# Kernel optimization log

Hardware: AMD Instinct MI355X
Metric: run time of the kernel (lower is better)

The kernel has to match this reference:

```python
import jax, jax.numpy as jnp
from jax import lax
import numpy as np

D_MODEL = 1024
BATCH = 8
SEQ = 4096
DEPTH = 2

ATTN_HEADS = 8
HEAD_DIM = 64
KV_GROUPS = 2
HEADS_PER_GROUP = ATTN_HEADS // KV_GROUPS
ATTN_DIM = ATTN_HEADS * HEAD_DIM
KV_DIM = KV_GROUPS * HEAD_DIM
N_NSA_BRANCHES = 3
CMP_BLOCK = 32
CMP_STRIDE = 16
CMP_HIDDEN = 2 * HEAD_DIM
SLC_BLOCK = 64
N_SELECT = 16
WINDOW = 512
Q_BLOCK = 64
FORCE_BONUS = 1000.0
RWKV_HEADS = 8
RWKV_HEAD_DIM = 64
RWKV_DIM = RWKV_HEADS * RWKV_HEAD_DIM
W_LORA = 64
A_LORA = 64
G_LORA = 128
RWKV_MIX_DIM = 3 * RWKV_DIM + W_LORA + A_LORA + G_LORA
N_BRANCHES = 2
D_FF = 4 * D_MODEL
NSA_DIM = ATTN_DIM + 6 * KV_DIM + N_NSA_BRANCHES * ATTN_HEADS
PROJ_DIM = NSA_DIM + RWKV_MIX_DIM + N_BRANCHES * D_MODEL
RMS_EPS = 1e-6
GN_EPS = 64e-5
NEG_INF = -1e30


def rms_norm(x, gain):
    xf = x.astype(jnp.float32)
    y = xf * lax.rsqrt(jnp.mean(xf * xf, axis=-1, keepdims=True) + RMS_EPS)
    return (y * gain.astype(jnp.float32)).astype(x.dtype)


def masked_softmax(s, mask):
    s = jnp.where(mask, s.astype(jnp.float32), NEG_INF)
    return jax.nn.softmax(s, axis=-1) * mask


def compress_blocks(kv, pos, w1, w2):
    S = kv.shape[2]
    n_cmp = (S - CMP_BLOCK) // CMP_STRIDE + 1
    idx = (jnp.arange(n_cmp) * CMP_STRIDE)[:, None] + jnp.arange(CMP_BLOCK)[None, :]
    blocks = kv[:, :, idx] + pos
    flat = blocks.reshape(blocks.shape[:3] + (CMP_BLOCK * HEAD_DIM,))
    return jax.nn.gelu(flat @ w1) @ w2


def nsa_attention(q, kc, vc, ks, vs, kw, vw, gates, q_gain, k_gain, cmp_pos, cmp_w1, cmp_w2):
    B, S, _ = q.shape
    dt = q.dtype
    scale = HEAD_DIM ** -0.5
    qh = rms_norm(q.reshape(B, S, KV_GROUPS, HEADS_PER_GROUP, HEAD_DIM), q_gain)
    qh = qh.transpose(0, 2, 3, 1, 4)
    heads = lambda t: t.reshape(B, S, KV_GROUPS, HEAD_DIM).transpose(0, 2, 1, 3)
    k_cmp = rms_norm(compress_blocks(heads(kc), cmp_pos[0], cmp_w1[0], cmp_w2[0]), k_gain[0])
    v_cmp = compress_blocks(heads(vc), cmp_pos[1], cmp_w1[1], cmp_w2[1])
    k_slc = rms_norm(heads(ks), k_gain[1])
    v_slc = heads(vs)
    k_win = rms_norm(heads(kw), k_gain[2])
    v_win = heads(vw)

    n_cmp = k_cmp.shape[2]
    n_slc = S // SLC_BLOCK
    k_sel = min(N_SELECT, n_slc)
    cmp_start = jnp.arange(n_cmp) * CMP_STRIDE
    cmp_end = cmp_start + CMP_BLOCK - 1
    slc_start = jnp.arange(n_slc) * SLC_BLOCK
    overlap = ((cmp_start[:, None] <= slc_start[None, :] + SLC_BLOCK - 1)
               & (cmp_end[:, None] >= slc_start[None, :])).astype(jnp.float32)
    k_slc_b = k_slc.reshape(B, KV_GROUPS, n_slc, SLC_BLOCK, HEAD_DIM)
    v_slc_b = v_slc.reshape(B, KV_GROUPS, n_slc, SLC_BLOCK, HEAD_DIM)
    pad = ((0, 0), (0, 0), (WINDOW, 0), (0, 0))
    k_win_p = jnp.pad(k_win, pad)
    v_win_p = jnp.pad(v_win, pad)
    b_ix = jnp.arange(B)[:, None, None, None]
    g_ix = jnp.arange(KV_GROUPS)[None, :, None, None]
    blk_ids = jnp.arange(n_slc)

    def block(qb):
        t0 = qb * Q_BLOCK
        tpos = t0 + jnp.arange(Q_BLOCK)
        qblk = lax.dynamic_slice_in_dim(qh, t0, Q_BLOCK, axis=3)
        cmask = cmp_end[None, :] <= tpos[:, None]
        p_c = masked_softmax(jnp.einsum('bghtd,bgnd->bghtn', qblk, k_cmp) * scale, cmask)
        o_c = jnp.einsum('bghtn,bgnd->bghtd', p_c.astype(dt), v_cmp)
        imp = jnp.einsum('bghtn,nj->bgtj', p_c, overlap)
        cur = tpos // SLC_BLOCK
        forced = ((blk_ids[None, :] == 0) | (blk_ids[None, :] == cur[:, None])
                  | (blk_ids[None, :] == cur[:, None] - 1))
        causal_blk = slc_start[None, :] <= tpos[:, None]
        imp = jnp.where(causal_blk, imp + jnp.where(forced, FORCE_BONUS, 0.0), -1.0)
        _, idx = lax.top_k(imp, k_sel)
        kg = k_slc_b[b_ix, g_ix, idx]
        vg = v_slc_b[b_ix, g_ix, idx]
        tok = idx[..., None] * SLC_BLOCK + jnp.arange(SLC_BLOCK)
        smask = (tok <= tpos[None, None, :, None, None]).reshape(B, KV_GROUPS, 1, Q_BLOCK, k_sel * SLC_BLOCK)
        s_s = jnp.einsum('bghtd,bgtkpd->bghtkp', qblk, kg) * scale
        p_s = masked_softmax(s_s.reshape(B, KV_GROUPS, HEADS_PER_GROUP, Q_BLOCK, k_sel * SLC_BLOCK), smask)
        p_s = p_s.reshape(B, KV_GROUPS, HEADS_PER_GROUP, Q_BLOCK, k_sel, SLC_BLOCK).astype(dt)
        o_s = jnp.einsum('bghtkp,bgtkpd->bghtd', p_s, vg)
        kwin = lax.dynamic_slice_in_dim(k_win_p, t0, Q_BLOCK + WINDOW, axis=2)
        vwin = lax.dynamic_slice_in_dim(v_win_p, t0, Q_BLOCK + WINDOW, axis=2)
        kpos = t0 - WINDOW + jnp.arange(Q_BLOCK + WINDOW)
        diff = tpos[:, None] - kpos[None, :]
        wmask = (kpos[None, :] >= 0) & (diff >= 0) & (diff < WINDOW)
        p_w = masked_softmax(jnp.einsum('bghtd,bgsd->bghts', qblk, kwin) * scale, wmask)
        o_w = jnp.einsum('bghts,bgsd->bghtd', p_w.astype(dt), vwin)
        return jnp.stack([o_c, o_s, o_w], axis=-2)

    out = lax.map(block, jnp.arange(S // Q_BLOCK))
    out = out.transpose(1, 0, 4, 2, 3, 5, 6).reshape(B, S, ATTN_HEADS, N_NSA_BRANCHES, HEAD_DIM)
    g = jax.nn.sigmoid(gates.reshape(B, S, ATTN_HEADS, N_NSA_BRANCHES))
    return jnp.einsum('bshcd,bshc->bshd', out, g).reshape(B, S, ATTN_DIM)


def rwkv7_time_mix(p, mu, w0, w_lora_up, a0, a_lora_up, g_lora_up, k_k, k_a, r_k, ln_w, ln_b):
    B, S, _ = p.shape
    f32 = jnp.float32
    dt = p.dtype
    shifted = jnp.pad(p, ((0, 0), (1, 0), (0, 0)))[:, :-1]
    p = p + (shifted - p) * mu
    splits = np.cumsum((RWKV_DIM, RWKV_DIM, RWKV_DIM, W_LORA, A_LORA)).tolist()
    r, k, v, wl, al, gl = jnp.split(p, splits, axis=-1)
    w = -jax.nn.softplus(-(w0 + jnp.tanh(wl) @ w_lora_up)) - 0.5
    decay = jnp.exp(-jnp.exp(w.astype(f32)))
    a = jax.nn.sigmoid(a0 + al @ a_lora_up)
    g = jax.nn.sigmoid(gl) @ g_lora_up
    hd = lambda t: t.reshape(B, S, RWKV_HEADS, RWKV_HEAD_DIM).astype(f32)
    kk = hd(k * k_k)
    kk = kk * lax.rsqrt(jnp.maximum(jnp.sum(kk * kk, axis=-1, keepdims=True), 1e-24))
    k = k * (1.0 + (a - 1.0) * k_a)
    rh, wh, kh, vh, ah = hd(r), hd(decay), hd(k), hd(v), hd(a)

    def step(state, inp):
        r_t, w_t, k_t, v_t, kk_t, a_t = inp
        sa = jnp.einsum('bhvk,bhk->bhv', state, -kk_t)
        state = (state * w_t[:, :, None, :] + sa[..., None] * (kk_t * a_t)[:, :, None, :]
                 + v_t[..., None] * k_t[:, :, None, :])
        return state, jnp.einsum('bhvk,bhk->bhv', state, r_t)

    tm = lambda t: jnp.moveaxis(t, 1, 0)
    state0 = jnp.zeros((B, RWKV_HEADS, RWKV_HEAD_DIM, RWKV_HEAD_DIM), f32)
    _, y = lax.scan(step, state0, (tm(rh), tm(wh), tm(kh), tm(vh), tm(kk), tm(ah)))
    y = jnp.moveaxis(y, 0, 1)
    mean = jnp.mean(y, axis=-1, keepdims=True)
    var = jnp.mean(jnp.square(y - mean), axis=-1, keepdims=True)
    y = ((y - mean) * lax.rsqrt(var + GN_EPS)).reshape(B, S, RWKV_DIM) * ln_w + ln_b
    bonus = jnp.sum(rh * kh * r_k, axis=-1, keepdims=True) * vh
    y = (y + bonus.reshape(B, S, RWKV_DIM)) * g
    return y.astype(dt)


def setup_inputs(seed: int = 0) -> dict:
    key = jax.random.key(seed)
    ks = jax.random.split(key, 32)
    f32 = jnp.float32
    nrm = lambda k, shape, s: jax.random.normal(k, shape, f32) * s
    L = DEPTH
    ramp = jnp.arange(RWKV_DIM, dtype=f32) / (RWKV_DIM - 1)
    return {
        "x": nrm(ks[0], (BATCH, SEQ, D_MODEL), 1.0),
        "mix_norm": 1.0 + nrm(ks[1], (L, D_MODEL), 0.02),
        "w_in": nrm(ks[2], (L, D_MODEL, PROJ_DIM), D_MODEL ** -0.5),
        "q_gain": 1.0 + nrm(ks[3], (L, HEAD_DIM), 0.02),
        "k_gain": 1.0 + nrm(ks[4], (L, N_NSA_BRANCHES, HEAD_DIM), 0.02),
        "cmp_pos": nrm(ks[5], (L, 2, CMP_BLOCK, HEAD_DIM), 0.1),
        "cmp_w1": nrm(ks[6], (L, 2, CMP_BLOCK * HEAD_DIM, CMP_HIDDEN), (CMP_BLOCK * HEAD_DIM) ** -0.5),
        "cmp_w2": nrm(ks[7], (L, 2, CMP_HIDDEN, HEAD_DIM), CMP_HIDDEN ** -0.5),
        "w_attn_branch": nrm(ks[8], (L, ATTN_DIM, D_MODEL), ATTN_DIM ** -0.5),
        "tok_mix": jax.random.uniform(ks[9], (L, RWKV_MIX_DIM), f32),
        "w0": -6.0 + 5.0 * ramp ** 0.9 + nrm(ks[10], (L, RWKV_DIM), 0.1),
        "w_lora_up": nrm(ks[11], (L, W_LORA, RWKV_DIM), 0.5 * W_LORA ** -0.5),
        "a0": nrm(ks[12], (L, RWKV_DIM), 0.1),
        "a_lora_up": nrm(ks[13], (L, A_LORA, RWKV_DIM), A_LORA ** -0.5),
        "g_lora_up": nrm(ks[14], (L, G_LORA, RWKV_DIM), G_LORA ** -0.5),
        "k_k": 0.85 + nrm(ks[15], (L, RWKV_DIM), 0.02),
        "k_a": 1.0 + nrm(ks[16], (L, RWKV_DIM), 0.02),
        "r_k": nrm(ks[17], (L, RWKV_HEADS, RWKV_HEAD_DIM), 0.1),
        "ln_x_w": 1.0 + nrm(ks[18], (L, RWKV_DIM), 0.02),
        "ln_x_b": nrm(ks[19], (L, RWKV_DIM), 0.02),
        "w_rwkv_branch": nrm(ks[20], (L, RWKV_DIM, D_MODEL), RWKV_DIM ** -0.5),
        "w_out": nrm(ks[21], (L, D_MODEL, D_MODEL), D_MODEL ** -0.5),
        "ffn_norm": 1.0 + nrm(ks[22], (L, D_MODEL), 0.02),
        "w_ffn_up": nrm(ks[23], (L, D_MODEL, D_FF), D_MODEL ** -0.5),
# ... rest of the reference not shown
```

## Files before the change

kernel.hip:

```cpp
#include <hip/hip_runtime.h>
#include <hip/hip_cooperative_groups.h>
#include <cstdio>
#include <cstdint>
namespace cg = cooperative_groups;
namespace pg8 {
#define PG8_LAS __attribute__((address_space(3)))
typedef unsigned short bf16_t;
typedef short bf16x8 __attribute__((ext_vector_type(8)));
typedef float f32x4 __attribute__((ext_vector_type(4)));
typedef unsigned u32x4 __attribute__((ext_vector_type(4)));
constexpr int BM = 256, BK = 64, HALF = 128, HTB = HALF * BK * 2  , STAGE_BYTES = 8 * HTB, NXCD = 8, WGM = 8;

__host__ __device__ __forceinline__ int lds_byte(int r, int c) { const int st = (r >> 4) * 2 + (c >> 5), rr = r & 15, cc = c & 31, ob = rr * 64 + cc * 2; return st * 1024 + (ob ^ (((ob >> 9) & 1) << 5)); }
__host__ __device__ __forceinline__ void stage_rc(int b, int& R, int& C) { const int st = b / 1024, sb = b % 1024, swz = sb ^ (((sb >> 9) & 1) << 5); R = (st >> 1) * 16 + swz / 64; C = (st & 1) * 32 + (swz % 64) / 2; }
__host__ __device__ __forceinline__ int perm32(int rho) { const int n = rho >> 4, i = rho & 15; return 8 * (i >> 2) + 4 * n + (i & 3); }

struct Unit { int pm, pn; };
struct Gemm { const bf16_t* A; const bf16_t* Bt; int M, N, K, lda; };

struct StaticOrder {
    int nM, nN, nwg, G, c;
    __host__ __device__ void init(int M, int N, int G_, int c_) { nM = M / BM; nN = N / BM; nwg = nM * nN; G = G_; c = c_; }
    __host__ __device__ bool next(int i, Unit& u) const {
        const long L = (long)i * G + c; if (L >= nwg) return false;
// ... 138 lines not shown
typedef __bf16 bf2_t __attribute__((ext_vector_type(2)));

DI int otid() { int t = threadIdx.x; asm volatile("" : "+v"(t)); return t; }
DI unsigned pk2(float a, float b) { f32x2 v = {a, b}; bf2_t r = __builtin_convertvector(v, bf2_t); return __builtin_bit_cast(unsigned, r); }
DI float bflo(unsigned w) { return __uint_as_float(w << 16); }
DI float bfhi(unsigned w) { return __uint_as_float(w & 0xffff0000u); }
DI float bf1(bf16_t h) { return __uint_as_float(((unsigned)h) << 16); }
DI bf16_t tobf(float x) { return (bf16_t)(pk2(x, 0.f) & 0xffffu); }
DI float sigm(float x) { return __builtin_amdgcn_rcpf(1.f + __expf(-x)); }
DI float tanh_fast(float x) { return 1.f - 2.f * __builtin_amdgcn_rcpf(1.f + __expf(2.f * x)); }
DI void unpack8(const u32x4 w, float* f) { f[0] = bflo(w.x); f[1] = bfhi(w.x); f[2] = bflo(w.y); f[3] = bfhi(w.y); f[4] = bflo(w.z); f[5] = bfhi(w.z); f[6] = bflo(w.w); f[7] = bfhi(w.w); }
DI u32x4 pack8(const float* f) { u32x4 w; w.x = pk2(f[0], f[1]); w.y = pk2(f[2], f[3]); w.z = pk2(f[4], f[5]); w.w = pk2(f[6], f[7]); return w; }
template <int CTRL> DI float dpp_add(float x) { return x + __builtin_bit_cast(float, __builtin_amdgcn_update_dpp(0, __builtin_bit_cast(int, x), CTRL, 0xf, 0xf, true)); }
DI float red4(float x) { x = dpp_add<0xB1>(x); x = dpp_add<0x4E>(x); return x; }
DI float red8(float x) { x = red4(x); x = dpp_add<0x141>(x); return x; }
DI float red16(float x) { x = red8(x); x = dpp_add<0x140>(x); return x; }
DI float wave_sum(float v) {
#pragma unroll
    for (int o = 1; o < 64; o <<= 1) v += __shfl_xor(v, o);
    return v;
}
#define MFMA16(a, b, c) __builtin_amdgcn_mfma_f32_16x16x32_bf16((a), (b), (c), 0, 0, 0)
#define MFMA32(a, b, c) __builtin_amdgcn_mfma_f32_32x32x16_bf16((a), (b), (c), 0, 0, 0)

constexpr int M_TOK = 32768, DM = 1024, SEQ = 4096;
constexpr int PP = 3096;
constexpr int NPROJ = 5144, NPROJ_P = 5376;
constexpr int C_Q = 0, C_KC = 512, C_VC = 640, C_KS = 768, C_VS = 896, C_KW = 1024, C_VW = 1152, C_NG = 1280, C_R = 1304, C_K = 1816, C_V = 2328,
              C_WL = 2840, C_AL = 2904, C_GL = 2968, C_GA = 3096;
constexpr size_t MiB = 1u << 20;
constexpr size_t WS_BIASP = 0, WS_KCN = 64 * 1024, WS_VCT = WS_KCN + 512 * 1024, WS_SS = 2 * MiB, WS_BAR = 3 * MiB;
constexpr size_t WS_W = 4 * MiB, WS_PROJ = 36 * MiB, WS_GATE = 230 * MiB, WS_PREP = 294 * MiB, WS_VST = 486 * MiB, WS_VWT = 494 * MiB, WS_H = 36 * MiB;
constexpr size_t WS_U = WS_PREP, WS_MERGED = WS_PREP, WS_HN = WS_PREP + 64 * MiB;
constexpr size_t W_IN = 0, W_A = 5505024, W_B = 6029312, W_OUT = 6553600, W_UP = 7602176, W_DOWN = 11796480, W_WL = 15990784, W_AL = 16023552, W_GL = 16056320,
                 W_C1 = 16121856, W_C2 = 16646144;
constexpr int LDS_BYTES = 155648;

struct Args { const float* in[25]; float* out; unsigned char* ws; int ph_lo, ph_hi; };
enum { I_X = 0, I_MIXNORM, I_WIN, I_QGAIN, I_KGAIN, I_CMPPOS, I_CMPW1, I_CMPW2, I_WATTN, I_TOKMIX, I_W0, I_WLORA, I_A0, I_ALORA, I_GLORA, I_KK, I_KA, I_RK, I_LNW, I_LNB,
       I_WRWKV, I_WOUT, I_FFNNORM, I_WUP, I_WDOWN };

#define XB_TMO      128
#define XB_XCNT(j)  (256  + 64 * (j))
#define XB_XSUB(j)  (1280 + 64 * (j))
#define XB_XGEN(j)  (2304 + 64 * (j))
#define XB_TOP      3328
#define XB_TOPGEN   3392
#define XCD_BAR_WORDS 3456
#define XB_SPIN_CAP (1u << 18)

__device__ __forceinline__ unsigned xb_ld(unsigned* p)              { return __hip_atomic_load(p, __ATOMIC_RELAXED, __HIP_MEMORY_SCOPE_AGENT); }
__device__ __forceinline__ unsigned xb_add(unsigned* p, unsigned v) { return __hip_atomic_fetch_add(p, v, __ATOMIC_RELAXED, __HIP_MEMORY_SCOPE_AGENT); }
__device__ __forceinline__ unsigned xb_xcc_id() { return (unsigned)__builtin_amdgcn_s_getreg((3 << 11) | 20) & 0xFu; }
#define XB_SPIN(cond, bar) do { unsigned _sp = 0; while (cond) { __builtin_amdgcn_s_sleep(1); \
    if ((++_sp & 255u) == 0u) { if (xb_ld(&(bar)[XB_TMO])) break; if (_sp > XB_SPIN_CAP) { atomicAdd(&(bar)[XB_TMO], 1u); break; } } } } while (0)

struct XcdBarrier {
    unsigned* bar; unsigned x;
    volatile LAS unsigned* st;
};

__device__ __forceinline__ XcdBarrier xcd_barrier_post(unsigned* bar, volatile LAS unsigned* st) {
    XcdBarrier b; b.bar = bar; b.x = xb_xcc_id(); b.st = st;
    if (threadIdx.x == 0) (void)xb_add(&bar[XB_XCNT(b.x)], 1u);
    return b;
}
// ... 49 lines not shown
#pragma unroll
        for (int ai = 0; ai < 2; ++ai)
#pragma unroll
            for (int m = 0; m < 4; ++m) {
                const size_t row = (size_t)(row0 + ai * HALF + m * 16);
                const float rs = ss ? rsqrtf(ss[row] * (1.f / 1024.f) + 1e-6f) : 1.f;
#pragma unroll
                for (int bj = 0; bj < 2; ++bj) {
                    const int col = col0 + bj * HALF;
                    f32x4 v0 = acc[ai][bj][m][0] * rs, v1 = acc[ai][bj][m][1] * rs;
                    if (col < C_GA) {
                        if (col >= C_NG && col < C_R) {
#pragma unroll
                            for (int e = 0; e < 4; ++e) { v0[e] = sigm(v0[e]); v1[e] = sigm(v1[e]); }
                        }
                        ::u32x4 w; w.x = cvt_pk_bf16(v0[0], v0[1]); w.y = cvt_pk_bf16(v0[2], v0[3]); w.z = cvt_pk_bf16(v1[0], v1[1]); w.w = cvt_pk_bf16(v1[2], v1[3]);
                        *(::u32x4*)(P + row * PP + col) = w;
                    } else if (col < NPROJ) {
                        unsigned q[8];
#pragma unroll
                        for (int e = 0; e < 4; ++e) { q[e] = (unsigned)__builtin_rintf(sigm(v0[e]) * 255.f); q[4 + e] = (unsigned)__builtin_rintf(sigm(v1[e]) * 255.f); }
                        ::u32x2 w; w.x = q[0] | (q[1] << 8) | (q[2] << 16) | (q[3] << 24); w.y = q[4] | (q[5] << 8) | (q[6] << 16) | (q[7] << 24);
                        *(::u32x2*)(G + row * 2048 + (col - C_GA)) = w;
                    }
                }
            }
    }
};
template <bool SECOND> struct EpiMerge {
    static constexpr bool PERM = true, AFTER_DRAIN = false;
    bf16_t* O; const uint8_t* G;
    __device__ __forceinline__ void operator()(const f32x4 (&acc)[2][2][4][2], const Unit& u, int wr, int wc, int fr, int fq) const {
        const int row0 = u.pm * BM + wr * 64 + fr, col0 = u.pn * BM + wc * 32 + 8 * fq;
        ::u32x2 cg[2]; ::u32x4 ct[2];
#pragma unroll
        for (int bj = 0; bj < 2; ++bj) { cg[bj] = *(const ::u32x2*)(G + (size_t)row0 * 2048 + (SECOND ? 1024 : 0) + col0 + bj * HALF); if (SECOND) ct[bj] = *(const ::u32x4*)(O + (size_t)row0 * 1024 + col0 + bj * HALF); }
#pragma unroll
        for (int it = 0; it < 8; ++it) {
            const int ai = it >> 2, m = it & 3;
            const size_t row = (size_t)(row0 + ai * HALF + m * 16);
            ::u32x2 ng[2]; ::u32x4 nt[2];
            if (it + 1 < 8) {
                const size_t row2 = (size_t)(row0 + ((it + 1) >> 2) * HALF + ((it + 1) & 3) * 16);
#pragma unroll
                for (int bj = 0; bj < 2; ++bj) { ng[bj] = *(const ::u32x2*)(G + row2 * 2048 + (SECOND ? 1024 : 0) + col0 + bj * HALF); if (SECOND) nt[bj] = *(const ::u32x4*)(O + row2 * 1024 + col0 + bj * HALF); }
            }
#pragma unroll
            for (int bj = 0; bj < 2; ++bj) {
                const ::u32x2 gq = cg[bj];
                float v[8];
#pragma unroll
                for (int e = 0; e < 4; ++e) { v[e] = acc[ai][bj][m][0][e] * ((float)((gq.x >> (8 * e)) & 255u) * (1.f / 255.f)); v[4 + e] = acc[ai][bj][m][1][e] * ((float)((gq.y >> (8 * e)) & 255u) * (1.f / 255.f)); }
                if (SECOND) { float tf[8]; unpack8(ct[bj], tf);
#pragma unroll
                    for (int e = 0; e < 8; ++e) v[e] += tf[e]; }
                *(::u32x4*)(O + row * 1024 + col0 + bj * HALF) = pack8(v);
            }
            asm volatile("" ::: "memory");
            if (it + 1 < 8) {
#pragma unroll
                for (int bj = 0; bj < 2; ++bj) { cg[bj] = ng[bj]; if (SECOND) ct[bj] = nt[bj]; }
            }
        }
    }
};
struct EpiResF32 {
    static constexpr bool PERM = false, AFTER_DRAIN = false;
    const float* base; float* out; bf16_t* xn; const float* gain; float* ss;
    __device__ __forceinline__ void operator()(const f32x4 (&acc)[2][2][4][2], const Unit& u, int wr, int wc, int fr, int fq) const {
        const int row0 = u.pm * BM + wr * 64 + fr, col0 = u.pn * BM + wc * 32 + 4 * fq;
        f32x4 gv[2][2];
        if (xn) {
#pragma unroll
            for (int bj = 0; bj < 2; ++bj)
#pragma unroll
                for (int n = 0; n < 2; ++n) gv[bj][n] = *(const f32x4*)(gain + col0 + bj * HALF + n * 16);
        }
        f32x4 cb[2][2];
#pragma unroll
        for (int bj = 0; bj < 2; ++bj)
#pragma unroll
            for (int n = 0; n < 2; ++n) cb[bj][n] = *(const f32x4*)(base + (size_t)row0 * 1024 + col0 + bj * HALF + n * 16);
#pragma unroll
        for (int it = 0; it < 8; ++it) {
            const int ai = it >> 2, m = it & 3;
            const int row = row0 + ai * HALF + m * 16;
            const size_t off = (size_t)row * 1024 + col0;
            f32x4 nb[2][2];
            if (it + 1 < 8) {
                const size_t off2 = (size_t)(row0 + ((it + 1) >> 2) * HALF + ((it + 1) & 3) * 16) * 1024 + col0;
#pragma unroll
                for (int bj = 0; bj < 2; ++bj)
#pragma unroll
                    for (int n = 0; n < 2; ++n) nb[bj][n] = *(const f32x4*)(base + off2 + bj * HALF + n * 16);
            }
            float sq = 0.f;
#pragma unroll
            for (int bj = 0; bj < 2; ++bj)
#pragma unroll
                for (int n = 0; n < 2; ++n) {
                    const f32x4 o = cb[bj][n] + acc[ai][bj][m][n];
                    *(f32x4*)(out + off + bj * HALF + n * 16) = o;
                    if (xn) { sq += (o[0] * o[0] + o[1] * o[1]) + (o[2] * o[2] + o[3] * o[3]); const f32x4 og = o * gv[bj][n];
                        ::u32x2 w; w.x = cvt_pk_bf16(og[0], og[1]); w.y = cvt_pk_bf16(og[2], og[3]); *(::u32x2*)(xn + off + bj * HALF + n * 16) = w; }
                }
            if (xn) { sq += __shfl_xor(sq, 16); sq += __shfl_xor(sq, 32); if (fq == 0) atomicAdd(ss + row, sq); }
            asm volatile("" ::: "memory");
            if (it + 1 < 8) {
#pragma unroll
                for (int bj = 0; bj < 2; ++bj)
#pragma unroll
                    for (int n = 0; n < 2; ++n) cb[bj][n] = nb[bj][n];
            }
        }
    }
};
struct EpiRelu2 {
    static constexpr bool PERM = true, AFTER_DRAIN = false;
    bf16_t* O; const float* ss;
    __device__ __forceinline__ void operator()(const f32x4 (&acc)[2][2][4][2], const Unit& u, int wr, int wc, int fr, int fq) const {
        const int row0 = u.pm * BM + wr * 64 + fr, col0 = u.pn * BM + wc * 32 + 8 * fq;
#pragma unroll
        for (int ai = 0; ai < 2; ++ai)
#pragma unroll
            for (int m = 0; m < 4; ++m) {
                const size_t row = (size_t)(row0 + ai * HALF + m * 16);
                const float r2 = 1.f / (ss[row] * (1.f / 1024.f) + 1e-6f);
#pragma unroll
                for (int bj = 0; bj < 2; ++bj) {
                    f32x4 v0 = acc[ai][bj][m][0], v1 = acc[ai][bj][m][1];
#pragma unroll
                    for (int e = 0; e < 4; ++e) { const float a = fmaxf(v0[e], 0.f), b = fmaxf(v1[e], 0.f); v0[e] = a * a * r2; v1[e] = b * b * r2; }
                    ::u32x4 w; w.x = cvt_pk_bf16(v0[0], v0[1]); w.y = cvt_pk_bf16(v0[2], v0[3]); w.z = cvt_pk_bf16(v1[0], v1[1]); w.w = cvt_pk_bf16(v1[2], v1[3]);
                    *(::u32x4*)(O + row * 4096 + col0 + bj * HALF) = w;
                }
            }
    }
};
}

DI void tr_item(const float* __restrict__ W, int K, int N, bf16_t* WT, LAS float* scr, int item, int lane, int nblk) {
    const int kb = item / nblk, nb = item % nblk, k0 = 64 * kb, n0 = 32 * nb;
    const int nn = n0 + (lane & 31);
    float v[32];
#pragma unroll
    for (int i = 0; i < 32; ++i) { const int kk = 2 * i + (lane >> 5); v[i] = (nn < N) ? W[(size_t)(k0 + kk) * N + nn] : 0.f; }
#pragma unroll
// ... 267 lines not shown
            acc2 = MFMA16(af, bf, acc2);
        }
#pragma unroll
        for (int r = 0; r < 4; ++r) os[(m * 16 + fq * 4 + r) * 64 + nt * 16 + fr] = acc2[r];
    }
    __syncthreads();
    if (tid < 256) {
        const int rowi = tid >> 3, d0 = (tid & 7) * 8, n = nq * 32 + rowi;
        float v[8];
#pragma unroll
        for (int i = 0; i < 8; ++i) v[i] = os[rowi * 64 + d0 + i];
        if (kv == 0) {
            float ss = 0.f;
#pragma unroll
            for (int i = 0; i < 8; ++i) ss += v[i] * v[i];
            ss = red8(ss);
            const float rstd = rsqrtf(ss * (1.f / 64.f) + 1e-6f);
            const float* gn = a.in[I_KGAIN] + (l * 3 + 0) * 64 + d0;
#pragma unroll
            for (int i = 0; i < 8; ++i) v[i] = (n == 255) ? 0.f : v[i] * rstd * gn[i];
            *(u32x4*)((bf16_t*)(a.ws + WS_KCN) + ((size_t)bg * 256 + n) * 64 + d0) = pack8(v);
        } else {
            bf16_t* vct = (bf16_t*)(a.ws + WS_VCT) + (size_t)bg * 64 * 256;
#pragma unroll
            for (int i = 0; i < 8; ++i) vct[(d0 + i) * 256 + n] = tobf(n == 255 ? 0.f : v[i]);
        }
    }
    __syncthreads();
}
DI void phase_prep(const Args& a, int l, LAS unsigned char* lds) {
#ifdef DUPPREP
    for (int it = blockIdx.x; it < 768; it += gridDim.x) { if (it < 256) compress_item(a, l, it, lds); else rwkv_prep_item(a, l, it - 256, lds); }
#endif
    for (int it = blockIdx.x; it < 1280; it += gridDim.x) {
        if (it < 256) compress_item(a, l, it, lds);
        else if (it < 768) rwkv_prep_item(a, l, it - 256, lds);
        else nsa_norm_item(a, l, it - 768, lds);
    }
}

DI f32x2 red16p(f32x2 x) { x.x = red16(x.x); x.y = red16(x.y); return x; }
template <int RPL>
DI void scan_bh(const Args& a, int bh, int halfsel, LAS unsigned char* lds) {
    const int tid = otid(), wid = tid >> 6, lane = tid & 63, vq = lane >> 4, kq = lane & 15;
    const bf16_t* src = (const bf16_t*)(a.ws + WS_PREP) + (size_t)bh * SEQ * 384;
    bf16_t* PROJ = (bf16_t*)(a.ws + WS_PROJ);
    const int b = bh >> 3, h = bh & 7;
    constexpr int T = 32, CH = T * 384, NL = CH / 2048;
    LAS float* opbuf = (LAS float*)lds;
    LAS unsigned char* ybuf = lds + 2 * CH * 4;
    const int row0 = RPL == 2 ? halfsel * 32 + (wid & 3) * 8 + vq * 2 : halfsel * 32 + wid * 4 + vq;
    const bool active = RPL == 2 ? wid < 4 : true;
    f32x2 S[4];
#pragma unroll
    for (int j = 0; j < 4; ++j) S[j] = (f32x2){0.f, 0.f};
    u32x2 ld[NL]; bool isd[NL];
#pragma unroll
    for (int j = 0; j < NL; ++j) { isd[j] = (((tid * 4 + j * 2048) % 384) >> 6) == 1; ld[j] = *(const u32x2*)(src + tid * 4 + j * 2048); }
#pragma unroll
    for (int j = 0; j < NL; ++j) { f32x4 f = {bflo(ld[j].x), bfhi(ld[j].x), bflo(ld[j].y), bfhi(ld[j].y)}; if (isd[j]) f = 1.f - f; *(LAS f32x4*)(opbuf + tid * 4 + j * 2048) = f; }
    __syncthreads();
#pragma unroll 1
    for (int c = 0; c < SEQ / T; ++c) {
        if (c + 1 < SEQ / T) {
#pragma unroll
            for (int j = 0; j < NL; ++j) ld[j] = *(const u32x2*)(src + (size_t)(c + 1) * CH + tid * 4 + j * 2048);
        }
        const LAS float* cur = opbuf + (c & 1) * CH;
        LAS unsigned char* yb = ybuf + (c & 1) * (T * 128);
        f32x4 r4 = *(const LAS f32x4*)(cur + kq * 4), d4 = *(const LAS f32x4*)(cur + 64 + kq * 4), k4 = *(const LAS f32x4*)(cur + 128 + kq * 4),
              kk4 = *(const LAS f32x4*)(cur + 192 + kq * 4), b4 = *(const LAS f32x4*)(cur + 256 + kq * 4);
// ... 7 lines not shown
                nr4 = *(const LAS f32x4*)(o + kq * 4); nd4 = *(const LAS f32x4*)(o + 64 + kq * 4); nk4 = *(const LAS f32x4*)(o + 128 + kq * 4);
                nkk4 = *(const LAS f32x4*)(o + 192 + kq * 4); nb4 = *(const LAS f32x4*)(o + 256 + kq * 4);
                if (RPL == 2) nv2 = *(const LAS f32x2*)(o + 320 + row0); else { nv2.x = o[320 + row0]; nv2.y = 0.f; }
            }
            if (RPL == 2) {
                f32x2 sa = S[0] * kk4[0]; sa += S[1] * kk4[1]; f32x2 sb = S[2] * kk4[2]; sb += S[3] * kk4[3]; sa += sb;
                sa = red16p(sa); sa = -sa;
#pragma unroll
                for (int j = 0; j < 4; ++j) S[j] = S[j] * d4[j] + sa * b4[j] + v2 * k4[j];
                f32x2 y = S[0] * r4[0]; y += S[1] * r4[1]; f32x2 yc = S[2] * r4[2]; yc += S[3] * r4[3]; y += yc;
                y = red16p(y);
                *(LAS unsigned*)(yb + st * 128 + row0 * 2) = pk2(y.x, y.y);
            } else {
                const f32x2 kk01 = {kk4[0], kk4[1]}, kk23 = {kk4[2], kk4[3]}, d01 = {d4[0], d4[1]}, d23 = {d4[2], d4[3]}, b01 = {b4[0], b4[1]}, b23 = {b4[2], b4[3]},
                            k01 = {k4[0], k4[1]}, k23 = {k4[2], k4[3]}, r01 = {r4[0], r4[1]}, r23 = {r4[2], r4[3]};
                f32x2 sa2 = S[0] * kk01; sa2 += S[1] * kk23;
                const float sa = -red16(sa2.x + sa2.y);
                S[0] = S[0] * d01 + sa * b01 + v2.x * k01; S[1] = S[1] * d23 + sa * b23 + v2.x * k23;
                f32x2 y2 = S[0] * r01; y2 += S[1] * r23;
                const float y = red16(y2.x + y2.y);
                if (kq == 0) *(LAS bf16_t*)(yb + st * 128 + row0 * 2) = tobf(y);
            }
            if (st < T - 1) { r4 = nr4; d4 = nd4; k4 = nk4; kk4 = nkk4; b4 = nb4; v2 = nv2; }
        }
        }
        if (c + 1 < SEQ / T) {
            LAS float* nb = opbuf + ((c + 1) & 1) * CH;
#pragma unroll
            for (int j = 0; j < NL; ++j) { f32x4 f = {bflo(ld[j].x), bfhi(ld[j].x), bflo(ld[j].y), bfhi(ld[j].y)}; if (isd[j]) f = 1.f - f; *(LAS f32x4*)(nb + tid * 4 + j * 2048) = f; }
        }
        __syncthreads();
        { if (tid < T * 4) { const int rowi = tid >> 2, seg = tid & 3;
            *(u32x4*)(PROJ + ((size_t)b * SEQ + c * T + rowi) * PP + C_R + h * 64 + halfsel * 32 + seg * 8) = *(const LAS u32x4*)(yb + rowi * 128 + halfsel * 64 + seg * 16); } }
    }
    __syncthreads();
}

constexpr int AT_IMP = 0, AT_SEL = 65536, AT_LINV = 66048, AT_BUF = 67072, AT_BUFSZ = 18432, AT_VOFF = 9216;
struct AttnCtx {
    bf16x8 q[4]; int t, tw, qi, hi, tid; unsigned long long mymask; int ncv, ncvw, ncvmin; float inv; LAS float* impw; LAS unsigned char* lds; bool nocompute;
};
template <int BR>
DI void attn_branch(const AttnCtx& c, unsigned long long tmask, const bf16_t* kbase, size_t kpitch, const bf16_t* vbase, size_t vpitch, f32x16 (&o)[2], float& lsum) {
    if (tmask == 0ull) return;
    const int rowi = c.tid >> 3, seg = c.tid & 7;
    const bf16_t* kg = kbase + (size_t)rowi * kpitch + seg * 8;
    const bf16_t* vg = vbase + (size_t)rowi * vpitch + seg * 8;
    unsigned long long m = tmask;
    int j = __ffsll((long long)m) - 1; m &= m - 1;
    u32x4 kr = *(const u32x4*)(kg + (size_t)j * 64 * kpitch), vr;
    if (BR != 0) vr = *(const u32x4*)(vg + j * 64);
    int it = 0;
    for (;;) {
        LAS bf16_t* Ks = (LAS bf16_t*)(c.lds + AT_BUF + (it & 1) * AT_BUFSZ); LAS bf16_t* Vs = (LAS bf16_t*)(c.lds + AT_BUF + (it & 1) * AT_BUFSZ + AT_VOFF);
        *(LAS u32x4*)(Ks + rowi * 72 + seg * 8) = kr;
        if (BR != 0) { *(LAS u32x2*)(Vs + rowi * 68 + seg * 8) = (u32x2){vr.x, vr.y}; *(LAS u32x2*)(Vs + rowi * 68 + seg * 8 + 4) = (u32x2){vr.z, vr.w}; }
        __syncthreads();
        const int jc = j; const bool more = m != 0ull;
        if (more) { j = __ffsll((long long)m) - 1; m &= m - 1; kr = *(const u32x4*)(kg + (size_t)j * 64 * kpitch); if (BR != 0) vr = *(const u32x4*)(vg + j * 64); }
        bool mine = true;
        if (BR == 2) mine = (c.mymask >> jc) & 1ull;
        const bool wave_on = (BR == 2 ? (__ballot(mine) != 0ull) : true) && !c.nocompute;
        if (wave_on) {
            const float sbias = (BR == 2 && !mine) ? -1e30f : 0.f;
            bool interior;
            if (BR <= 1) interior = jc * 64 + 64 <= c.ncvmin;
// ... 181 lines not shown
        lsum += __shfl_xor(lsum, 32);
        const float sc = lsum > 0.f ? g_s / lsum : 0.f;
#pragma unroll
        for (int i = 0; i < 16; ++i) { ot[0][i] += ob[0][i] * sc; ot[1][i] += ob[1][i] * sc; ob[0][i] = 0.f; ob[1][i] = 0.f; }
    }
    {
        const int jlo = qb >= 8 ? qb - 8 : 0;
        const unsigned long long wm = ((qb == 63 ? ~0ull : ((1ull << (qb + 1)) - 1ull)) >> jlo) << jlo;
        float lsum = 0.f;
        attn_branch<3>(c, wm, PROJ + (size_t)b * SEQ * PP + C_KW + g * 64, PP, (const bf16_t*)(a.ws + WS_VWT) + (size_t)bg * 64 * SEQ, SEQ, ob, lsum);
        lsum += __shfl_xor(lsum, 32);
        const float sc = lsum > 0.f ? g_w / lsum : 0.f;
#pragma unroll
        for (int i = 0; i < 16; ++i) { ot[0][i] += ob[0][i] * sc; ot[1][i] += ob[1][i] * sc; }
    }
    if (!dry || a.ph_hi == 12345) {
        bf16_t* op = PROJ + qrow * PP + C_Q + head * 64 + 4 * hi;
#pragma unroll
        for (int mt = 0; mt < 2; ++mt)
#pragma unroll
            for (int gq = 0; gq < 4; ++gq) { u32x2 w; w.x = pk2(ot[mt][4 * gq], ot[mt][4 * gq + 1]); w.y = pk2(ot[mt][4 * gq + 2], ot[mt][4 * gq + 3]); *(u32x2*)(op + mt * 32 + gq * 8) = w; }
    }
    __syncthreads();
}
#ifndef SCAN_RPL
#define SCAN_RPL 2
#endif
DI void phase_mix(const Args& a, int l, LAS unsigned char* lds) {
    const int nscan = 128;
    if ((int)blockIdx.x < nscan) {
#ifdef DUPSCAN
        for (int rep = 0; rep < 2; ++rep)
#endif
        { scan_bh<SCAN_RPL>(a, blockIdx.x >> 1, blockIdx.x & 1, lds); }
        if (gridDim.x - nscan == 128) { const int sb = blockIdx.x, xcd = sb & 7, slot = sb >> 3; attn_item(a, l, slot * 16 + 2 * xcd, lds); }
    } else { const int na = gridDim.x - nscan;
#ifdef DUPATTN
        for (int it = blockIdx.x - nscan; it < 1024; it += na) attn_item(a, l, it, lds, true);
#endif
        if (na == 128) {
            const int ab = blockIdx.x - nscan, xcd = ab & 7, slot = ab >> 3;
            for (int r = 0; r < 8; ++r) {
                const int bg = 2 * xcd + (r >> 2), rr = r & 3;
                const int qb = rr == 0 ? 63 - slot : rr == 1 ? slot : rr == 2 ? 47 - slot : 16 + slot;
                if (r == 1) continue;
                attn_item(a, l, qb * 16 + bg, lds);
            }
        } else { for (int it = blockIdx.x - nscan; it < 1024; it += na) attn_item(a, l, it, lds); } }
}

DI void post_item(const Args& a, int l, int item, LAS unsigned char* lds) {
    const int tid = otid(), wid = tid >> 6, lane = tid & 63, fr = lane & 15, fq = lane >> 4;
    const int b = item >> 6, t0 = (item & 63) * 64;
    bf16_t* PROJ = (bf16_t*)(a.ws + WS_PROJ); const bf16_t* PREP = (const bf16_t*)(a.ws + WS_PREP); const bf16_t* W = (const bf16_t*)(a.ws + WS_W);
    LAS bf16_t* A_g = (LAS bf16_t*)lds; LAS bf16_t* z_s = (LAS bf16_t*)(lds + 17408);
    const float* mu = a.in[I_TOKMIX] + l * 1792;
    {
        const int token = tid >> 3, part = tid & 7; const size_t row = (size_t)b * SEQ + t0 + token; const bool hp = (t0 + token) > 0;
#pragma unroll
        for (int hf = 0; hf < 2; ++hf) {
            float v[8]; const int cc = part * 16 + hf * 8;
            lerp8(PROJ + row * PP + C_GL + cc, PROJ + (row - 1) * PP + C_GL + cc, hp, mu + (C_GL - C_R) + cc, v);
#pragma unroll
            for (int i = 0; i < 8; ++i) v[i] = sigm(v[i]);
            *(LAS u32x4*)(A_g + token * 136 + cc) = pack8(v);
        }
    }
    {
        const int cgp = tid & 63, head = cgp >> 3, k0 = (cgp & 7) * 8, c = cgp * 8;
        float rk[8], lw[8], lb[8];
        {
            const float* srcs[3] = {a.in[I_RK] + l * 512 + c, a.in[I_LNW] + l * 512 + c, a.in[I_LNB] + l * 512 + c};
            float* dsts[3] = {rk, lw, lb};
#pragma unroll
            for (int q = 0; q < 3; ++q) { const f32x4 t0v = *(const f32x4*)srcs[q], t1v = *(const f32x4*)(srcs[q] + 4);
#pragma unroll
                for (int i = 0; i < 4; ++i) { dsts[q][i] = t0v[i]; dsts[q][4 + i] = t1v[i]; } }
        }
        u32x4 raw[4];
        auto load_unit = [&](int u) {
            const int token = u * 8 + (tid >> 6); const size_t row = (size_t)b * SEQ + t0 + token;
            raw[0] = *(const u32x4*)(PROJ + row * PP + C_R + c);
            const bf16_t* ip = PREP + ((size_t)(b * 8 + head) * SEQ + t0 + token) * 384 + k0;
            raw[1] = *(const u32x4*)ip; raw[2] = *(const u32x4*)(ip + 128); raw[3] = *(const u32x4*)(ip + 320);
        };
        load_unit(0);
#pragma unroll 1
        for (int u = 0; u < 8; ++u) {
            const int token = u * 8 + (tid >> 6);
            float y[8], r[8], k[8], v[8];
            unpack8(raw[0], y); unpack8(raw[1], r); unpack8(raw[2], k); unpack8(raw[3], v);
            if (u + 1 < 8) load_unit(u + 1);
            float sm = 0.f;
#pragma unroll
            for (int i = 0; i < 8; ++i) sm += y[i];
            const float mean = red8(sm) * (1.f / 64.f);
            float sv = 0.f;
#pragma unroll
            for (int i = 0; i < 8; ++i) { y[i] -= mean; sv += y[i] * y[i]; }
            const float rstd = rsqrtf(red8(sv) * (1.f / 64.f) + 64e-5f);
            float dot = 0.f;
#pragma unroll
            for (int i = 0; i < 8; ++i) dot += r[i] * k[i] * rk[i];
            dot = red8(dot);
            float z[8];
#pragma unroll
            for (int i = 0; i < 8; ++i) z[i] = y[i] * rstd * lw[i] + lb[i] + dot * v[i];
            *(LAS u32x4*)(z_s + token * 512 + c) = pack8(z);
        }
    }
    __syncthreads();
    {
        f32x4 acc[4][4];
#pragma unroll
        for (int m = 0; m < 4; ++m)
#pragma unroll
            for (int n = 0; n < 4; ++n) acc[m][n] = (f32x4){0.f, 0.f, 0.f, 0.f};
// ... 124 lines not shown
```

Baseline: 4.378 ms.

## Fuse RWKV prep into the scan kernel with producer warps, drop prep phase

Moves the RWKV-7 per-token preparation (token shift, LoRA decay and a-gate MFMAs, kk normalisation) out of the separate prep phase and into the scan block. Warps 4-7 now produce the per-chunk operands straight into double-buffered LDS while warps 0-3 run the recurrence. The scan output goes to a dedicated Y buffer, and the post phase reads a slimmer 192-wide PREP record. The aim is to cut the global round trip of the 384-wide prep tensor and one phase of work, at the cost of making the latency-bound scan blocks heavier. It also simplifies the merge and residual epilogues by dropping their manual software prefetch.

```diff
diff --git a/kernel.hip b/kernel.hip
--- a/kernel.hip
+++ b/kernel.hip
@@ -194,6 +194,7 @@
 constexpr size_t WS_BIASP = 0, WS_KCN = 64 * 1024, WS_VCT = WS_KCN + 512 * 1024, WS_SS = 2 * MiB, WS_BAR = 3 * MiB;
 constexpr size_t WS_W = 4 * MiB, WS_PROJ = 36 * MiB, WS_GATE = 230 * MiB, WS_PREP = 294 * MiB, WS_VST = 486 * MiB, WS_VWT = 494 * MiB, WS_H = 36 * MiB;
 constexpr size_t WS_U = WS_PREP, WS_MERGED = WS_PREP, WS_HN = WS_PREP + 64 * MiB;
+constexpr size_t WS_Y = WS_PREP + 96 * MiB;
 constexpr size_t W_IN = 0, W_A = 5505024, W_B = 6029312, W_OUT = 6553600, W_UP = 7602176, W_DOWN = 11796480, W_WL = 15990784, W_AL = 16023552, W_GL = 16056320,
                  W_C1 = 16121856, W_C2 = 16646144;
 constexpr int LDS_BYTES = 155648;
@@ -309,36 +310,26 @@
     bf16_t* O; const uint8_t* G;
     __device__ __forceinline__ void operator()(const f32x4 (&acc)[2][2][4][2], const Unit& u, int wr, int wc, int fr, int fq) const {
         const int row0 = u.pm * BM + wr * 64 + fr, col0 = u.pn * BM + wc * 32 + 8 * fq;
-        ::u32x2 cg[2]; ::u32x4 ct[2];
-#pragma unroll
-        for (int bj = 0; bj < 2; ++bj) { cg[bj] = *(const ::u32x2*)(G + (size_t)row0 * 2048 + (SECOND ? 1024 : 0) + col0 + bj * HALF); if (SECOND) ct[bj] = *(const ::u32x4*)(O + (size_t)row0 * 1024 + col0 + bj * HALF); }
-#pragma unroll
-        for (int it = 0; it < 8; ++it) {
-            const int ai = it >> 2, m = it & 3;
-            const size_t row = (size_t)(row0 + ai * HALF + m * 16);
-            ::u32x2 ng[2]; ::u32x4 nt[2];
-            if (it + 1 < 8) {
-                const size_t row2 = (size_t)(row0 + ((it + 1) >> 2) * HALF + ((it + 1) & 3) * 16);
-#pragma unroll
-                for (int bj = 0; bj < 2; ++bj) { ng[bj] = *(const ::u32x2*)(G + row2 * 2048 + (SECOND ? 1024 : 0) + col0 + bj * HALF); if (SECOND) nt[bj] = *(const ::u32x4*)(O + row2 * 1024 + col0 + bj * HALF); }
+#pragma unroll
+        for (int ai = 0; ai < 2; ++ai)
+#pragma unroll
+            for (int m = 0; m < 4; ++m) {
+                const size_t row = (size_t)(row0 + ai * HALF + m * 16);
+#pragma unroll
+                for (int bj = 0; bj < 2; ++bj) {
+                    const int col = col0 + bj * HALF;
+                    const ::u32x2 gq = *(const ::u32x2*)(G + row * 2048 + (SECOND ? 1024 : 0) + col);
+                    float v[8];
+#pragma unroll
+                    for (int e = 0; e < 4; ++e) { v[e] = acc[ai][bj][m][0][e] * ((float)((gq.x >> (8 * e)) & 255u) * (1.f / 255.f)); v[4 + e] = acc[ai][bj][m][1][e] * ((float)((gq.y >> (8 * e)) & 255u) * (1.f / 255.f)); }
+                    ::u32x4* op = (::u32x4*)(O + row * 1024 + col);
+                    if (SECOND) { const ::u32x4 t = *op; float tf[8]; unpack8(t, tf);
+#pragma unroll
+                        for (int e = 0; e < 8; ++e) v[e] += tf[e]; }
+                    *op = pack8(v);
+                }
+                asm volatile("" ::: "memory");
             }
-#pragma unroll
-            for (int bj = 0; bj < 2; ++bj) {
-                const ::u32x2 gq = cg[bj];
-                float v[8];
-#pragma unroll
-                for (int e = 0; e < 4; ++e) { v[e] = acc[ai][bj][m][0][e] * ((float)((gq.x >> (8 * e)) & 255u) * (1.f / 255.f)); v[4 + e] = acc[ai][bj][m][1][e] * ((float)((gq.y >> (8 * e)) & 255u) * (1.f / 255.f)); }
-                if (SECOND) { float tf[8]; unpack8(ct[bj], tf);
-#pragma unroll
-                    for (int e = 0; e < 8; ++e) v[e] += tf[e]; }
-                *(::u32x4*)(O + row * 1024 + col0 + bj * HALF) = pack8(v);
-            }
-            asm volatile("" ::: "memory");
-            if (it + 1 < 8) {
-#pragma unroll
-                for (int bj = 0; bj < 2; ++bj) { cg[bj] = ng[bj]; if (SECOND) ct[bj] = nt[bj]; }
-            }
-        }
     }
 };
 struct EpiResF32 {
@@ -353,43 +344,25 @@
 #pragma unroll
                 for (int n = 0; n < 2; ++n) gv[bj][n] = *(const f32x4*)(gain + col0 + bj * HALF + n * 16);
         }
-        f32x4 cb[2][2];
-#pragma unroll
-        for (int bj = 0; bj < 2; ++bj)
-#pragma unroll
-            for (int n = 0; n < 2; ++n) cb[bj][n] = *(const f32x4*)(base + (size_t)row0 * 1024 + col0 + bj * HALF + n * 16);
-#pragma unroll
-        for (int it = 0; it < 8; ++it) {
-            const int ai = it >> 2, m = it & 3;
-            const int row = row0 + ai * HALF + m * 16;
-            const size_t off = (size_t)row * 1024 + col0;
-            f32x4 nb[2][2];
-            if (it + 1 < 8) {
-                const size_t off2 = (size_t)(row0 + ((it + 1) >> 2) * HALF + ((it + 1) & 3) * 16) * 1024 + col0;
+#pragma unroll
+        for (int ai = 0; ai < 2; ++ai)
+#pragma unroll
+            for (int m = 0; m < 4; ++m) {
+                const int row = row0 + ai * HALF + m * 16;
+                const size_t off = (size_t)row * 1024 + col0;
+                float sq = 0.f;
 #pragma unroll
                 for (int bj = 0; bj < 2; ++bj)
 #pragma unroll
-                    for (int n = 0; n < 2; ++n) nb[bj][n] = *(const f32x4*)(base + off2 + bj * HALF + n * 16);
+                    for (int n = 0; n < 2; ++n) {
+                        const f32x4 b = *(const f32x4*)(base + off + bj * HALF + n * 16); const f32x4 o = b + acc[ai][bj][m][n];
+                        *(f32x4*)(out + off + bj * HALF + n * 16) = o;
+                        if (xn) { sq += (o[0] * o[0] + o[1] * o[1]) + (o[2] * o[2] + o[3] * o[3]); const f32x4 og = o * gv[bj][n];
+                            ::u32x2 w; w.x = cvt_pk_bf16(og[0], og[1]); w.y = cvt_pk_bf16(og[2], og[3]); *(::u32x2*)(xn + off + bj * HALF + n * 16) = w; }
+                    }
+                if (xn) { sq += __shfl_xor(sq, 16); sq += __shfl_xor(sq, 32); if (fq == 0) atomicAdd(ss + row, sq); }
+                asm volatile("" ::: "memory");
             }
-            float sq = 0.f;
-#pragma unroll
-            for (int bj = 0; bj < 2; ++bj)
-#pragma unroll
-                for (int n = 0; n < 2; ++n) {
-                    const f32x4 o = cb[bj][n] + acc[ai][bj][m][n];
-                    *(f32x4*)(out + off + bj * HALF + n * 16) = o;
-                    if (xn) { sq += (o[0] * o[0] + o[1] * o[1]) + (o[2] * o[2] + o[3] * o[3]); const f32x4 og = o * gv[bj][n];
-                        ::u32x2 w; w.x = cvt_pk_bf16(og[0], og[1]); w.y = cvt_pk_bf16(og[2], og[3]); *(::u32x2*)(xn + off + bj * HALF + n * 16) = w; }
-                }
-            if (xn) { sq += __shfl_xor(sq, 16); sq += __shfl_xor(sq, 32); if (fq == 0) atomicAdd(ss + row, sq); }
-            asm volatile("" ::: "memory");
-            if (it + 1 < 8) {
-#pragma unroll
-                for (int bj = 0; bj < 2; ++bj)
-#pragma unroll
-                    for (int n = 0; n < 2; ++n) cb[bj][n] = nb[bj][n];
-            }
-        }
     }
 };
 struct EpiRelu2 {
@@ -723,11 +696,18 @@
 #ifdef DUPPREP
     for (int it = blockIdx.x; it < 768; it += gridDim.x) { if (it < 256) compress_item(a, l, it, lds); else rwkv_prep_item(a, l, it - 256, lds); }
 #endif
+#ifdef OLD_PREP
     for (int it = blockIdx.x; it < 1280; it += gridDim.x) {
         if (it < 256) compress_item(a, l, it, lds);
         else if (it < 768) rwkv_prep_item(a, l, it - 256, lds);
         else nsa_norm_item(a, l, it - 768, lds);
     }
+#else
+    for (int it = blockIdx.x; it < 768; it += gridDim.x) {
+        if (it < 256) compress_item(a, l, it, lds);
+        else nsa_norm_item(a, l, it - 256, lds);
+    }
+#endif
 }
 
 DI f32x2 red16p(f32x2 x) { x.x = red16(x.x); x.y = red16(x.y); return x; }
@@ -801,6 +781,172 @@
         __syncthreads();
         { if (tid < T * 4) { const int rowi = tid >> 2, seg = tid & 3;
             *(u32x4*)(PROJ + ((size_t)b * SEQ + c * T + rowi) * PP + C_R + h * 64 + halfsel * 32 + seg * 8) = *(const LAS u32x4*)(yb + rowi * 128 + halfsel * 64 + seg * 16); } }
+    }
+    __syncthreads();
+}
+
+DI void scan_bh2(const Args& a, int l, int bh, int halfsel, LAS unsigned char* lds) {
+    const int tid = otid(), wid = tid >> 6, lane = tid & 63;
+    const int b = bh >> 3, h = bh & 7;
+    constexpr int T = 32, CH = T * 384;
+    LAS float* opbuf = (LAS float*)lds;
+    LAS unsigned char* ybuf = lds + 2 * CH * 4;
+    bf16_t* PROJ = (bf16_t*)(a.ws + WS_PROJ);
+    if (wid < 4) {
+        const int vq = lane >> 4, kq = lane & 15;
+        const int row0 = halfsel * 32 + wid * 8 + vq * 2;
+        bf16_t* Y = (bf16_t*)(a.ws + WS_Y);
+        f32x2 S[4];
+#pragma unroll
+        for (int j = 0; j < 4; ++j) S[j] = (f32x2){0.f, 0.f};
+        __syncthreads();
+#pragma unroll 1
+        for (int c = 0; c < SEQ / T; ++c) {
+            const LAS float* cur = opbuf + (c & 1) * CH;
+            LAS unsigned char* yb = ybuf + (c & 1) * (T * 128);
+            f32x4 r4 = *(const LAS f32x4*)(cur + kq * 4), d4 = *(const LAS f32x4*)(cur + 64 + kq * 4), k4 = *(const LAS f32x4*)(cur + 128 + kq * 4),
+                  kk4 = *(const LAS f32x4*)(cur + 192 + kq * 4), b4 = *(const LAS f32x4*)(cur + 256 + kq * 4);
+            f32x2 v2 = *(const LAS f32x2*)(cur + 320 + row0);
+#pragma unroll
+            for (int st = 0; st < T; ++st) {
+                f32x4 nr4, nd4, nk4, nkk4, nb4; f32x2 nv2;
+                if (st < T - 1) {
+                    const LAS float* o = cur + (st + 1) * 384;
+                    nr4 = *(const LAS f32x4*)(o + kq * 4); nd4 = *(const LAS f32x4*)(o + 64 + kq * 4); nk4 = *(const LAS f32x4*)(o + 128 + kq * 4);
+                    nkk4 = *(const LAS f32x4*)(o + 192 + kq * 4); nb4 = *(const LAS f32x4*)(o + 256 + kq * 4); nv2 = *(const LAS f32x2*)(o + 320 + row0);
+                }
+                f32x2 sa = S[0] * kk4[0]; sa += S[1] * kk4[1]; f32x2 sb = S[2] * kk4[2]; sb += S[3] * kk4[3]; sa += sb;
+                sa = red16p(sa); sa = -sa;
+#pragma unroll
+                for (int j = 0; j < 4; ++j) S[j] = S[j] * d4[j] + sa * b4[j] + v2 * k4[j];
+                f32x2 y = S[0] * r4[0]; y += S[1] * r4[1]; f32x2 yc = S[2] * r4[2]; yc += S[3] * r4[3]; y += yc;
+                y = red16p(y);
+                *(LAS unsigned*)(yb + st * 128 + row0 * 2) = pk2(y.x, y.y);
+                if (st < T - 1) { r4 = nr4; d4 = nd4; k4 = nk4; kk4 = nkk4; b4 = nb4; v2 = nv2; }
+            }
+            __syncthreads();
+            if (tid < T * 4) { const int rowi = tid >> 2, seg = tid & 3;
+                *(u32x4*)(Y + ((size_t)b * SEQ + c * T + rowi) * 512 + h * 64 + halfsel * 32 + seg * 8) = *(const LAS u32x4*)(yb + rowi * 128 + halfsel * 64 + seg * 16); }
+        }
+    } else {
+        const int lw = wid - 4, token = lane >> 3, part = lane & 7, fr = lane & 15, fq = lane >> 4;
+        const int c8 = part * 8, ch = h * 64 + c8;
+        LAS unsigned char* scr = lds + 2 * CH * 4 + 2 * T * 128 + lw * 7168;
+        LAS bf16_t* A_w = (LAS bf16_t*)scr; LAS bf16_t* A_a = (LAS bf16_t*)(scr + 2304);
+        LAS bf16_t* a_s = (LAS bf16_t*)(scr + 4608); LAS bf16_t* omd_s = (LAS bf16_t*)(scr + 5632);
+        const bf16_t* W = (const bf16_t*)(a.ws + WS_W);
+        bf16_t* PREP3 = (bf16_t*)(a.ws + WS_PREP);
+        const float* mu = a.in[I_TOKMIX] + l * 1792;
+        float mur[8], muk[8], muv[8], kkp[8], kap[8], muw[8], mua[8];
+        {
+            const float* srcs[7] = {mu + ch, mu + 512 + ch, mu + 1024 + ch, a.in[I_KK] + l * 512 + ch, a.in[I_KA] + l * 512 + ch, mu + (C_WL - C_R) + c8, mu + (C_AL - C_R) + c8};
+            float* dsts[7] = {mur, muk, muv, kkp, kap, muw, mua};
+#pragma unroll
+            for (int q = 0; q < 7; ++q) { const f32x4 t0 = *(const f32x4*)srcs[q], t1 = *(const f32x4*)(srcs[q] + 4);
+#pragma unroll
+                for (int i = 0; i < 4; ++i) { dsts[q][i] = t0[i]; dsts[q][4 + i] = t1[i]; } }
+        }
+        float w0c[4], a0c[4];
+#pragma unroll
+        for (int n = 0; n < 4; ++n) { w0c[n] = a.in[I_W0][l * 512 + h * 64 + n * 16 + fr]; a0c[n] = a.in[I_A0][l * 512 + h * 64 + n * 16 + fr]; }
+        { const u32x4 z = {0u, 0u, 0u, 0u}; *(LAS u32x4*)(A_w + (8 + token) * 72 + c8) = z; *(LAS u32x4*)(A_a + (8 + token) * 72 + c8) = z; }
+        u32x4 nxt[10];
+        auto load_rows = [&](int cc2) {
+            const int tg2 = cc2 * T + lw * 8 + token; const bool hp2 = tg2 > 0; const u32x4 z = {0u, 0u, 0u, 0u};
+            const bf16_t* pr = PROJ + ((size_t)b * SEQ + tg2) * PP;
+            nxt[0] = *(const u32x4*)(pr + C_WL + c8); nxt[1] = hp2 ? *(const u32x4*)(pr - PP + C_WL + c8) : z;
+            nxt[2] = *(const u32x4*)(pr + C_AL + c8); nxt[3] = hp2 ? *(const u32x4*)(pr - PP + C_AL + c8) : z;
+            nxt[4] = *(const u32x4*)(pr + C_R + ch);  nxt[5] = hp2 ? *(const u32x4*)(pr - PP + C_R + ch) : z;
+            nxt[6] = *(const u32x4*)(pr + C_K + ch);  nxt[7] = hp2 ? *(const u32x4*)(pr - PP + C_K + ch) : z;
+            nxt[8] = *(const u32x4*)(pr + C_V + ch);  nxt[9] = hp2 ? *(const u32x4*)(pr - PP + C_V + ch) : z;
+        };
+        load_rows(0);
+#pragma unroll 1
+        for (int cc = 0; cc <= SEQ / T; ++cc) {
+            if (cc < SEQ / T) {
+                const int tg = cc * T + lw * 8 + token;
+                const u32x4 rw0 = nxt[0], rw1 = nxt[1], ra0 = nxt[2], ra1 = nxt[3], rr0 = nxt[4], rr1 = nxt[5], rk0 = nxt[6], rk1 = nxt[7], rv0 = nxt[8], rv1 = nxt[9];
+                bf16x8 bwq[2][4];
+#pragma unroll
+                for (int ks = 0; ks < 2; ++ks)
+#pragma unroll
+                    for (int n = 0; n < 4; ++n) bwq[ks][n] = *(const bf16x8*)(W + W_WL + (size_t)(h * 64 + n * 16 + fr) * 64 + ks * 32 + fq * 8);
+                float cf[8], pf[8], t8[8];
+                unpack8(rw0, cf); unpack8(rw1, pf);
+#pragma unroll
+                for (int i = 0; i < 8; ++i) t8[i] = tanh_fast(cf[i] + (pf[i] - cf[i]) * muw[i]);
+                *(LAS u32x4*)(A_w + token * 72 + c8) = pack8(t8);
+                unpack8(ra0, cf); unpack8(ra1, pf);
+#pragma unroll
+                for (int i = 0; i < 8; ++i) t8[i] = cf[i] + (pf[i] - cf[i]) * mua[i];
+                *(LAS u32x4*)(A_a + token * 72 + c8) = pack8(t8);
+                asm volatile("s_waitcnt lgkmcnt(0)" ::: "memory");
+#pragma unroll
+                for (int which = 0; which < 2; ++which) {
+                    f32x4 acc[4];
+#pragma unroll
+                    for (int n = 0; n < 4; ++n) acc[n] = (f32x4){0.f, 0.f, 0.f, 0.f};
+                    const LAS bf16_t* As = which ? A_a : A_w;
+#pragma unroll
+                    for (int ks = 0; ks < 2; ++ks) {
+                        const bf16x8 af = *(const LAS bf16x8*)(As + fr * 72 + ks * 32 + fq * 8);
+#pragma unroll
+                        for (int n = 0; n < 4; ++n) acc[n] = MFMA16(af, bwq[ks][n], acc[n]);
+                    }
+                    if (which == 0) {
+#pragma unroll
+                        for (int ks = 0; ks < 2; ++ks)
+#pragma unroll
+                            for (int n = 0; n < 4; ++n) bwq[ks][n] = *(const bf16x8*)(W + W_AL + (size_t)(h * 64 + n * 16 + fr) * 64 + ks * 32 + fq * 8);
+                    }
+                    if (fq < 2) {
+                        LAS bf16_t* dst = which ? a_s : omd_s;
+#pragma unroll
+                        for (int n = 0; n < 4; ++n)
+#pragma unroll
+                            for (int r = 0; r < 4; ++r) {
+                                float res;
+                                if (which) res = sigm(a0c[n] + acc[n][r]);
+                                else { const float x = -(w0c[n] + acc[n][r]); const float ew = 0.60653065971f * __builtin_amdgcn_rcpf(1.f + __expf(x));
+                                       res = ew > 0.03f ? 1.f - __expf(-ew) : ew * (1.f - ew * (0.5f - ew * (1.f / 6.f))); }
+                                dst[(fq * 4 + r) * 64 + n * 16 + fr] = tobf(res);
+                            }
+                    }
+                }
+                asm volatile("s_waitcnt lgkmcnt(0)" ::: "memory");
+                float r[8], k[8], v[8], av[8], od[8];
+                unpack8(rr0, cf); unpack8(rr1, pf);
+#pragma unroll
+                for (int i = 0; i < 8; ++i) r[i] = cf[i] + (pf[i] - cf[i]) * mur[i];
+                unpack8(rk0, cf); unpack8(rk1, pf);
+#pragma unroll
+                for (int i = 0; i < 8; ++i) k[i] = cf[i] + (pf[i] - cf[i]) * muk[i];
+                unpack8(rv0, cf); unpack8(rv1, pf);
+#pragma unroll
+                for (int i = 0; i < 8; ++i) v[i] = cf[i] + (pf[i] - cf[i]) * muv[i];
+                unpack8(*(const LAS u32x4*)(a_s + token * 64 + c8), av); unpack8(*(const LAS u32x4*)(omd_s + token * 64 + c8), od);
+                float kk[8], bb[8], kp[8]; float ss = 0.f;
+#pragma unroll
+                for (int i = 0; i < 8; ++i) { kk[i] = k[i] * kkp[i]; ss += kk[i] * kk[i]; }
+                ss = red8(ss);
+                const float rn = rsqrtf(fmaxf(ss, 1e-24f));
+#pragma unroll
+                for (int i = 0; i < 8; ++i) { kk[i] *= rn; bb[i] = kk[i] * av[i]; kp[i] = k[i] * (1.f + (av[i] - 1.f) * kap[i]); }
+                const u32x4 r16 = pack8(r), kp16 = pack8(kp), kk16 = pack8(kk), bb16 = pack8(bb), v16 = pack8(v);
+                if (halfsel == 0) { bf16_t* op = PREP3 + ((size_t)bh * SEQ + tg) * 192 + c8; *(u32x4*)op = r16; *(u32x4*)(op + 64) = kp16; *(u32x4*)(op + 128) = v16; }
+                LAS float* ob = opbuf + (cc & 1) * CH + (lw * 8 + token) * 384 + c8;
+                unpack8(r16, t8);  *(LAS f32x4*)(ob) = (f32x4){t8[0], t8[1], t8[2], t8[3]};       *(LAS f32x4*)(ob + 4) = (f32x4){t8[4], t8[5], t8[6], t8[7]};
+#pragma unroll
+                for (int i = 0; i < 8; ++i) t8[i] = 1.f - od[i];
+                *(LAS f32x4*)(ob + 64) = (f32x4){t8[0], t8[1], t8[2], t8[3]};  *(LAS f32x4*)(ob + 68) = (f32x4){t8[4], t8[5], t8[6], t8[7]};
+                unpack8(kp16, t8); *(LAS f32x4*)(ob + 128) = (f32x4){t8[0], t8[1], t8[2], t8[3]}; *(LAS f32x4*)(ob + 132) = (f32x4){t8[4], t8[5], t8[6], t8[7]};
+                unpack8(kk16, t8); *(LAS f32x4*)(ob + 192) = (f32x4){t8[0], t8[1], t8[2], t8[3]}; *(LAS f32x4*)(ob + 196) = (f32x4){t8[4], t8[5], t8[6], t8[7]};
+                unpack8(bb16, t8); *(LAS f32x4*)(ob + 256) = (f32x4){t8[0], t8[1], t8[2], t8[3]}; *(LAS f32x4*)(ob + 260) = (f32x4){t8[4], t8[5], t8[6], t8[7]};
+                unpack8(v16, t8);  *(LAS f32x4*)(ob + 320) = (f32x4){t8[0], t8[1], t8[2], t8[3]}; *(LAS f32x4*)(ob + 324) = (f32x4){t8[4], t8[5], t8[6], t8[7]};
+                if (cc + 1 < SEQ / T) load_rows(cc + 1);
+            }
+            __syncthreads();
+        }
     }
     __syncthreads();
 }
@@ -1048,7 +1194,7 @@
 #ifdef DUPSCAN
         for (int rep = 0; rep < 2; ++rep)
 #endif
-        { scan_bh<SCAN_RPL>(a, blockIdx.x >> 1, blockIdx.x & 1, lds); }
+        { scan_bh2(a, l, blockIdx.x >> 1, blockIdx.x & 1, lds); }
         if (gridDim.x - nscan == 128) { const int sb = blockIdx.x, xcd = sb & 7, slot = sb >> 3; attn_item(a, l, slot * 16 + 2 * xcd, lds); }
     } else { const int na = gridDim.x - nscan;
 #ifdef DUPATTN
@@ -1096,9 +1242,9 @@
         u32x4 raw[4];
         auto load_unit = [&](int u) {
             const int token = u * 8 + (tid >> 6); const size_t row = (size_t)b * SEQ + t0 + token;
-            raw[0] = *(const u32x4*)(PROJ + row * PP + C_R + c);
-            const bf16_t* ip = PREP + ((size_t)(b * 8 + head) * SEQ + t0 + token) * 384 + k0;
-            raw[1] = *(const u32x4*)ip; raw[2] = *(const u32x4*)(ip + 128); raw[3] = *(const u32x4*)(ip + 320);
+            raw[0] = *(const u32x4*)((const bf16_t*)(a.ws + WS_Y) + row * 512 + c);
+            const bf16_t* ip = PREP + ((size_t)(b * 8 + head) * SEQ + t0 + token) * 192 + k0;
+            raw[1] = *(const u32x4*)ip; raw[2] = *(const u32x4*)(ip + 64); raw[3] = *(const u32x4*)(ip + 128);
         };
         load_unit(0);
 #pragma unroll 1
```

After: 4.312 ms. About the same (-1.5%).
